# Kernel tuning notes

Hardware: AMD Instinct MI355X
Metric: run time of the kernel (lower is better)

Reference implementation:

```python
"""Two-layer hybrid streaming-encoder trunk with parallel head groups (Hymba-style).

Each layer uses Gemma-2 sandwich RMSNorm. The token-mixing sub-layer starts from one
normalised input and one combined input projection. Its columns are split between
  * a gated DeltaNet head group: short causal conv on q/k/v, per-head decay,
    delta-rule state computed chunkwise, gated per-head RMSNorm output;
  * a multi-head latent attention head group: low-rank q and kv compression,
    decoupled rotary key shared by all heads, block-causal chunk mask.
The two group outputs are concatenated and passed through one output projection.
The channel mixer is a dense squared-ReLU MLP.

Inputs : x (BATCH, SEQ, D_MODEL) float32, positions (BATCH, SEQ) int32,
         per-layer parameters stacked along a leading DEPTH axis.
Output : (BATCH, SEQ, D_MODEL)
"""
import jax, jax.numpy as jnp
from jax import lax
import numpy as np

D_MODEL = 1024
BATCH = 2
SEQ = 8192
DEPTH = 2

CHUNK = 64
Q_BLOCK = 128
NORM_EPS = 1e-6

GDN_HEADS = 4
GDN_HEAD_DIM = 128
GDN_WIDTH = GDN_HEADS * GDN_HEAD_DIM
CONV_WIDTH = 4

MLA_HEADS = 8
MLA_NOPE_DIM = 64
MLA_ROPE_DIM = 32
MLA_V_DIM = 64
MLA_Q_RANK = 256
MLA_KV_RANK = 128
MLA_WIDTH = MLA_HEADS * MLA_V_DIM
ROPE_THETA = 10000.0

MIX_WIDTH = GDN_WIDTH + MLA_WIDTH
D_FF = 4 * D_MODEL

IN_SIZES = (GDN_WIDTH, GDN_WIDTH, GDN_WIDTH, GDN_WIDTH, GDN_HEADS, GDN_HEADS,
            MLA_Q_RANK, MLA_KV_RANK, MLA_ROPE_DIM)
IN_WIDTH = 4 * GDN_WIDTH + 2 * GDN_HEADS + MLA_Q_RANK + MLA_KV_RANK + MLA_ROPE_DIM


def rms_norm(x, gain):
    xf = x.astype(jnp.float32)
    y = xf * lax.rsqrt(jnp.mean(xf * xf, axis=-1, keepdims=True) + NORM_EPS)
    return (y * gain.astype(jnp.float32)).astype(x.dtype)


def l2_norm(x):
    xf = x.astype(jnp.float32)
    return xf * lax.rsqrt(jnp.sum(xf * xf, axis=-1, keepdims=True) + NORM_EPS)


def causal_depthwise_conv(x, w):
    k = w.shape[0]
    return lax.conv_general_dilated(
        x, w[:, None, :].astype(x.dtype), window_strides=(1,), padding=[(k - 1, 0)],
        dimension_numbers=("NWC", "WIO", "NWC"), feature_group_count=x.shape[-1])


def rope_angles(positions):
    inv_freq = ROPE_THETA ** (-jnp.arange(0, MLA_ROPE_DIM, 2, dtype=jnp.float32) / MLA_ROPE_DIM)
    ang = positions.astype(jnp.float32)[..., None] * inv_freq
    return jnp.cos(ang), jnp.sin(ang)


def apply_rope(x, cos, sin):
    xf = x.astype(jnp.float32)
    x1, x2 = jnp.split(xf, 2, axis=-1)
    return jnp.concatenate([x1 * cos - x2 * sin, x2 * cos + x1 * sin], axis=-1).astype(x.dtype)


def gated_delta_rule(q, k, v, beta, log_a):
    """Chunkwise gated delta rule (float32).
    S_t = a_t (I - beta_t k_t k_t^T) S_{t-1} + beta_t k_t v_t^T,  o_t = S_t^T q_t.
    q, k: (B,S,H,Dk); v: (B,S,H,Dv); beta, log_a: (B,S,H). Returns (B,S,H,Dv)."""
    b, s, h, dk = q.shape
    dv = v.shape[-1]
    n = s // CHUNK

    def chunks(t):
        t = t.reshape((b, n, CHUNK, h) + t.shape[3:])
        return jnp.moveaxis(t, 3, 1)

    q, k, v = chunks(q), chunks(k), chunks(v)
    beta, log_a = chunks(beta), chunks(log_a)
    g = jnp.cumsum(log_a, axis=-1)
    idx = jnp.arange(CHUNK)
    strict = idx[:, None] > idx[None, :]
    causal = idx[:, None] >= idx[None, :]
    gdiff = g[..., :, None] - g[..., None, :]
    decay_strict = jnp.exp(jnp.where(strict, gdiff, -jnp.inf))
    decay_causal = jnp.exp(jnp.where(causal, gdiff, -jnp.inf))

    k_beta = k * beta[..., None]
    a_mat = jnp.einsum("bhnid,bhnjd->bhnij", k_beta, k) * decay_strict
    eye = jnp.eye(CHUNK, dtype=jnp.float32)
    t_inv = lax.linalg.triangular_solve(eye + a_mat, jnp.broadcast_to(eye, a_mat.shape),
                                        left_side=True, lower=True)
    u = t_inv @ (v * beta[..., None])
    w = t_inv @ (k_beta * jnp.exp(g)[..., None])
    p = jnp.einsum("bhnid,bhnjd->bhnij", q, k) * decay_causal
    q_dec = q * jnp.exp(g)[..., None]
    g_last = g[..., -1]
    k_dec = k * jnp.exp(g_last[..., None] - g)[..., None]

    def step(state, xs):
        q_c, k_c, u_c, w_c, p_c, gl = xs
        v_new = u_c - jnp.einsum("bhcd,bhde->bhce", w_c, state)
        o = (jnp.einsum("bhcd,bhde->bhce", q_c, state)
             + jnp.einsum("bhij,bhje->bhie", p_c, v_new))
        state = state * jnp.exp(gl)[..., None, None] + jnp.einsum("bhcd,bhce->bhde", k_c, v_new)
        return state, o

    xs = tuple(jnp.moveaxis(t, 2, 0) for t in (q_dec, k_dec, u, w, p, g_last))
    state0 = jnp.zeros((b, h, dk, dv), jnp.float32)
    _, o = lax.scan(step, state0, xs)
    return jnp.transpose(o, (1, 0, 3, 2, 4)).reshape(b, s, h, dv)


def gated_deltanet_group(q, k, v, gate, a_logit, b_logit, conv_w, a_log, dt_bias, out_norm):
    bsz, s, _ = q.shape
    qkv = jax.nn.silu(causal_depthwise_conv(jnp.concatenate([q, k, v], axis=-1), conv_w))
    q, k, v = jnp.split(qkv, 3, axis=-1)
    q = l2_norm(q.reshape(bsz, s, GDN_HEADS, GDN_HEAD_DIM)) * (GDN_HEAD_DIM ** -0.5)
    k = l2_norm(k.reshape(bsz, s, GDN_HEADS, GDN_HEAD_DIM))
    v = v.reshape(bsz, s, GDN_HEADS, GDN_HEAD_DIM).astype(jnp.float32)
    beta = jax.nn.sigmoid(b_logit.astype(jnp.float32))
    log_a = -jnp.exp(a_log.astype(jnp.float32)) * jax.nn.softplus(
        a_logit.astype(jnp.float32) + dt_bias.astype(jnp.float32))
    o = gated_delta_rule(q, k, v, beta, log_a)
    g = jax.nn.silu(gate.astype(jnp.float32)).reshape(bsz, s, GDN_HEADS, GDN_HEAD_DIM)
    o = rms_norm(o, out_norm) * g
    return o.reshape(bsz, s, GDN_WIDTH).astype(gate.dtype)


def mla_group(c_q, c_kv, k_rope, cos, sin, q_norm, w_q_up, kv_norm, w_kv_up):
    b, s, _ = c_q.shape
    dqk = MLA_NOPE_DIM + MLA_ROPE_DIM
    q = (rms_norm(c_q, q_norm) @ w_q_up).reshape(b, s, MLA_HEADS, dqk)
    q_nope, q_rope = q[..., :MLA_NOPE_DIM], q[..., MLA_NOPE_DIM:]
    kv = (rms_norm(c_kv, kv_norm) @ w_kv_up).reshape(b, s, MLA_HEADS, MLA_NOPE_DIM + MLA_V_DIM)
    k_nope, v = kv[..., :MLA_NOPE_DIM], kv[..., MLA_NOPE_DIM:]
    q_rope = apply_rope(q_rope, cos[:, :, None, :], sin[:, :, None, :])
    k_rope = apply_rope(k_rope, cos, sin)
    q = jnp.concatenate([q_nope, q_rope], axis=-1)
    k = jnp.concatenate(
        [k_nope, jnp.broadcast_to(k_rope[:, :, None, :], (b, s, MLA_HEADS, MLA_ROPE_DIM))], axis=-1)
    scale = dqk ** -0.5
    n_blk = s // Q_BLOCK
    q_blocks = jnp.moveaxis(q.reshape(b, n_blk, Q_BLOCK, MLA_HEADS, dqk), 1, 0)
    key_chunk = jnp.arange(s) // CHUNK

    def attend(xs):
        q_b, blk = xs
        q_chunk = (blk * Q_BLOCK + jnp.arange(Q_BLOCK)) // CHUNK
        scores = jnp.einsum("bqhd,bkhd->bhqk", q_b, k,
                            preferred_element_type=jnp.float32) * scale
        mask = key_chunk[None, :] <= q_chunk[:, None]
        probs = jax.nn.softmax(jnp.where(mask, scores, -jnp.inf), axis=-1).astype(v.dtype)
        return jnp.einsum("bhqk,bkhd->bqhd", probs, v)

    o = lax.map(attend, (q_blocks, jnp.arange(n_blk)))
    return jnp.moveaxis(o, 0, 1).reshape(b, s, MLA_WIDTH)


def setup_inputs(seed: int = 0) -> dict:
    key = jax.random.key(seed)
    ks = jax.random.split(key, 20)
    f32 = jnp.float32

    def normal(k, shape, fan_in):
        return jax.random.normal(k, shape, f32) * (fan_in ** -0.5)

    def gain(k, shape):
        return 1.0 + 0.1 * jax.random.normal(k, shape, f32)

    x = jax.random.normal(ks[0], (BATCH, SEQ, D_MODEL), f32)
    offsets = jax.random.randint(ks[1], (BATCH, 1), 0, 4096)
    positions = (offsets + jnp.arange(SEQ)[None, :]).astype(jnp.int32)
    a_log = jnp.log(jax.random.uniform(ks[2], (DEPTH, GDN_HEADS), f32, 1.0, 16.0))
    dt = jnp.exp(jax.random.uniform(ks[3], (DEPTH, GDN_HEADS), f32,
                                    float(np.log(1e-3)), float(np.log(1e-1))))
    dt_bias = dt + jnp.log(-jnp.expm1(-dt))
    return {
        "x": x,
        "positions": positions,
        "mix_pre_norm": gain(ks[4], (DEPTH, D_MODEL)),
        "w_in": normal(ks[5], (DEPTH, D_MODEL, IN_WIDTH), D_MODEL),
        "conv_w": normal(ks[6], (DEPTH, CONV_WIDTH, 3 * GDN_WIDTH), CONV_WIDTH),
        "a_log": a_log,
        "dt_bias": dt_bias,
        "gdn_out_norm": gain(ks[7], (DEPTH, GDN_HEAD_DIM)),
        "q_norm": gain(ks[8], (DEPTH, MLA_Q_RANK)),
        "w_q_up": normal(ks[9], (DEPTH, MLA_Q_RANK, MLA_HEADS * (MLA_NOPE_DIM + MLA_ROPE_DIM)), MLA_Q_RANK),
        "kv_norm": gain(ks[10], (DEPTH, MLA_KV_RANK)),
        "w_kv_up": normal(ks[11], (DEPTH, MLA_KV_RANK, MLA_HEADS * (MLA_NOPE_DIM + MLA_V_DIM)), MLA_KV_RANK),
        "w_out": normal(ks[12], (DEPTH, MIX_WIDTH, D_MODEL), MIX_WIDTH),
        "mix_post_norm": gain(ks[13], (DEPTH, D_MODEL)),
        "ffn_pre_norm": gain(ks[14], (DEPTH, D_MODEL)),
        "w_up": normal(ks[15], (DEPTH, D_MODEL, D_FF), D_MODEL),
        "w_down": normal(ks[16], (DEPTH, D_FF, D_MODEL), D_FF),
        "ffn_post_norm": gain(ks[17], (DEPTH, D_MODEL)),
    }


def reference(x, positions, mix_pre_norm, w_in, conv_w, a_log, dt_bias, gdn_out_norm,
              q_norm, w_q_up, kv_norm, w_kv_up, w_out, mix_post_norm,
              ffn_pre_norm, w_up, w_down, ffn_post_norm):
    cos, sin = rope_angles(positions)
    offsets = [int(o) for o in np.cumsum(IN_SIZES)[:-1]]
    for l in range(DEPTH):
        h = rms_norm(x, mix_pre_norm[l])
        proj = h @ w_in[l]
        gq, gk, gv, gg, ga, gb, cq, ckv, kr = jnp.split(proj, offsets, axis=-1)
        o_gdn = gated_deltanet_group(gq, gk, gv, gg, ga, gb, conv_w[l], a_log[l],
                                     dt_bias[l], gdn_out_norm[l])
        o_mla = mla_group(cq, ckv, kr, cos, sin, q_norm[l], w_q_up[l], kv_norm[l], w_kv_up[l])
        mixed = jnp.concatenate([o_gdn.astype(x.dtype), o_mla.astype(x.dtype)], axis=-1) @ w_out[l]
        x = x + rms_norm(mixed, mix_post_norm[l])
        h = rms_norm(x, ffn_pre_norm[l])
        f = jnp.square(jax.nn.relu(h @ w_up[l])) @ w_down[l]
        x = x + rms_norm(f, ffn_post_norm[l])
    return x
```

## Files before the change

### kernel.hip

```cpp
#include <hip/hip_runtime.h>
#include <cstdio>
#include <cstdint>
namespace pg8 {
#define PG8_LAS __attribute__((address_space(3)))
typedef unsigned short bf16_t;
typedef short bf16x8 __attribute__((ext_vector_type(8)));
typedef float f32x4 __attribute__((ext_vector_type(4)));
typedef unsigned u32x4 __attribute__((ext_vector_type(4)));
constexpr int BM = 256, BK = 64, HALF = 128, HTB = HALF * BK * 2  , STAGE_BYTES = 8 * HTB, NXCD = 8, WGM = 8;

__host__ __device__ __forceinline__ int lds_byte(int r, int c) { const int st = (r >> 4) * 2 + (c >> 5), rr = r & 15, cc = c & 31, ob = rr * 64 + cc * 2; return st * 1024 + (ob ^ (((ob >> 9) & 1) << 5)); }
__host__ __device__ __forceinline__ void stage_rc(int b, int& R, int& C) { const int st = b / 1024, sb = b % 1024, swz = sb ^ (((sb >> 9) & 1) << 5); R = (st >> 1) * 16 + swz / 64; C = (st & 1) * 32 + (swz % 64) / 2; }
__host__ __device__ __forceinline__ int perm32(int rho) { const int n = rho >> 4, i = rho & 15; return 8 * (i >> 2) + 4 * n + (i & 3); }

struct Unit { int pm, pn; };
struct Gemm { const bf16_t* A; const bf16_t* Bt; int M, N, K; };

struct StaticOrder {
    int nM, nN, nwg, G, c;
    __host__ __device__ __forceinline__ void init(int M, int N, int G_, int c_) { nM = M / BM; nN = N / BM; nwg = nM * nN; G = G_; c = c_; }
    __host__ __device__ __forceinline__ bool next(int i, Unit& u) const {
        const long L = (long)i * G + c; if (L >= nwg) return false;
        int wgid = (int)L; { const int q = nwg / NXCD, r = nwg % NXCD, xcd = wgid % NXCD, off = wgid / NXCD; wgid = (xcd < r ? xcd * (q + 1) : r * (q + 1) + (xcd - r) * q) + off; }
        const int nig = WGM * nN, gid = wgid / nig, fm = gid * WGM, gsz = (nM - fm) < WGM ? (nM - fm) : WGM;
// ... 779 lines not shown
#pragma unroll
        for (int s = 0; s < 4; ++s) acc = __builtin_amdgcn_mfma_f32_32x32x16_bf16(*(const GLAS bf16x8*)(Ar + 16 * s), *(const GLAS bf16x8*)(Br + 8 * ((2 * s + hi) ^ px)), acc, 0, 0, 0);
        unsigned char* up = ub + OFF_U + (ib * 4 + dvb) * 2048 + lane * 32;
        *(bf16x8*)up = pack8(acc, 0); *(bf16x8*)(up + 16) = pack8(acc, 8);
    }
    {
        const int dkb = wave >> 1, ib = wave & 1;
        const GLAS unsigned short* Ar = KBGt + (32 * dkb + r32) * VTP; const int px = (2 * dkb + (r32 >> 4)) & 7; const GLAS unsigned short* Br = Tb + (32 * ib + r32) * TP + 8 * hi;
        f32x16 acc = f32x16{};
#pragma unroll
        for (int s = 0; s < 4; ++s) acc = __builtin_amdgcn_mfma_f32_32x32x16_bf16(*(const GLAS bf16x8*)(Ar + 8 * ((2 * s + hi) ^ px)), *(const GLAS bf16x8*)(Br + 16 * s), acc, 0, 0, 0);
#pragma unroll
        for (int r = 0; r < 16; ++r) acc[r] = -acc[r];
        const int fb = (ib * 4 + dkb) * 2;
        *(bf16x8*)(ub + OFF_W + fb * 1024 + lane * 16) = pack8(acc, 0); *(bf16x8*)(ub + OFF_W + (fb + 1) * 1024 + lane * 16) = pack8(acc, 8);
    }
    __syncthreads();
}

constexpr int OBUF_OFF = 2 * DMA_BYTES, OBP = 136, OBUF_BYTES = 64 * OBP * 2, SCAN_LDS = OBUF_OFF + 2 * OBUF_BYTES;
template <int MODE>
__device__ __forceinline__ void scan_bh(int bh, const unsigned char* ops, const unsigned short* GG, unsigned short* CAT, char* shm, int tid_in) {
    int tid_ = tid_in; asm volatile("" : "+v"(tid_));
    const int tid = tid_, lane = tid & 63, wave = __builtin_amdgcn_readfirstlane(tid >> 6), r32 = lane & 31, hi = lane >> 5;
    const int b = bh >> 2, h = bh & 3;
    const unsigned lds0 = (unsigned)(uintptr_t)shm;
    const unsigned char* ub0 = ops + (size_t)(bh * 128) * UNIT_BYTES;
#define GDN_DMA(n, bufi) do { const unsigned char* src_ = ub0 + (size_t)(n) * UNIT_BYTES + wave * 1024 + lane * 16; const unsigned dst_ = lds0 + (bufi) * DMA_BYTES + wave * 1024; \
        _Pragma("unroll") for (int x_ = 0; x_ < 7; ++x_) glds16(src_ + x_ * 8192, (unsigned)__builtin_amdgcn_readfirstlane(dst_ + x_ * 8192)); } while (0)
#define GDN_DMA14(n, bufi) do { const unsigned char* src_ = ub0 + (size_t)(n) * UNIT_BYTES + (wave & 3) * 1024 + lane * 16; const unsigned dst_ = lds0 + (bufi) * DMA_BYTES + (wave & 3) * 1024; \
        _Pragma("unroll") for (int x_ = 0; x_ < 14; ++x_) glds16(src_ + x_ * 4096, (unsigned)__builtin_amdgcn_readfirstlane(dst_ + x_ * 4096)); } while (0)
    const int ptk = 16 * (wave & 3) + (lane >> 2), pcol = 32 * (lane & 3);
    const unsigned short* gg0 = GG + ((size_t)b * 8192) * 512 + h * 128; unsigned short* cat0 = CAT + ((size_t)b * 8192) * 1024 + h * 128;
    f32x16 St[4];
#pragma unroll
    for (int d = 0; d < 4; ++d) St[d] = f32x16{};
    u32x4 uraw[2][2] = {}; float gl = 0.f;
    GDN_DMA(0, 0);
    if (wave < 4) {
#pragma unroll
        for (int ib = 0; ib < 2; ++ib) { const unsigned char* up = ub0 + OFF_U + (ib * 4 + wave) * 2048 + lane * 32; uraw[ib][0] = *(const u32x4*)up; uraw[ib][1] = *(const u32x4*)(up + 16); }
        gl = *(const float*)(ub0 + OFF_SC);
    }
    for (int n = 0; n <= 128; ++n) {
        asm volatile("s_waitcnt vmcnt(0) lgkmcnt(0)\n\ts_barrier" ::: "memory");
        if (wave < 4) {
            if (n == 128) break;
            if (MODE & 8) continue;
            const GLAS char* buf = (const GLAS char*)(shm) + (n & 1) * DMA_BYTES + lane * 16;
            const float glc = gl;
            f32x16 vacc[2], oacc[2];
#pragma unroll
            for (int ib = 0; ib < 2; ++ib) { oacc[ib] = f32x16{};
#pragma unroll
                for (int r = 0; r < 16; ++r) { const unsigned w = uraw[ib][r >> 3][(r & 7) >> 1]; vacc[ib][r] = __builtin_bit_cast(float, (r & 1) ? (w & 0xffff0000u) : (w << 16)); } }
            asm volatile("" : "+v"(vacc[0]), "+v"(vacc[1]));
            if (n + 1 < 128) { const unsigned char* ubn = ub0 + (size_t)(n + 1) * UNIT_BYTES;
#pragma unroll
                for (int ib = 0; ib < 2; ++ib) { const unsigned char* up = ubn + OFF_U + (ib * 4 + wave) * 2048 + lane * 32; uraw[ib][0] = *(const u32x4*)up; uraw[ib][1] = *(const u32x4*)(up + 16); }
                gl = *(const float*)(ubn + OFF_SC); }
            constexpr int SCAN_PF = 6;
            bf16x8 fr[SCAN_PF];
#define GDN_FOFF(i) ((i) < 32 ? (((i) & 1) ? OFF_Q : OFF_W) + ((i) >> 1) * 1024 \
                   : (i) < 48 ? OFF_KT + (((((i) - 32) & 3) * 2 + ((((i) - 32) >> 2) >> 1)) * 2 + ((((i) - 32) >> 2) & 1)) * 1024 \
                   : OFF_P + ((((i) - 48) % 3 == 0 ? 0 : ((i) - 48) % 3 == 1 ? 2 : 3) * 2 + ((i) - 48) / 3) * 1024)
#pragma unroll
            for (int j = 0; j < SCAN_PF; ++j) fr[j] = *(const GLAS bf16x8*)(buf + GDN_FOFF(j));
            bf16x8 Sb[4][2];
#pragma unroll
            for (int d = 0; d < 4; ++d) { Sb[d][0] = pack8(St[d], 0); Sb[d][1] = pack8(St[d], 8); }
            bf16x8 vb[2][2];
            __builtin_amdgcn_sched_barrier(0);
#pragma clang loop unroll(full)
            for (int i = 0; i < 54; ++i) {
                const bf16x8 af = fr[i % SCAN_PF];
                if (i + SCAN_PF < 54) fr[i % SCAN_PF] = *(const GLAS bf16x8*)(buf + GDN_FOFF(i + SCAN_PF));
                if (i < 32) { const int f = i >> 1, ib = f >> 3, d = (f >> 1) & 3, sx = f & 1;
                    if (i & 1) oacc[ib] = __builtin_amdgcn_mfma_f32_32x32x16_bf16(af, Sb[d][sx], oacc[ib], 0, 0, 0); else vacc[ib] = __builtin_amdgcn_mfma_f32_32x32x16_bf16(af, Sb[d][sx], vacc[ib], 0, 0, 0);
                    St[i >> 3][(i & 7) * 2] *= glc; St[i >> 3][(i & 7) * 2 + 1] *= glc;
                } else if (i < 48) {
                    if (i == 32) {
#pragma unroll
                        for (int ib = 0; ib < 2; ++ib) { vb[ib][0] = pack8(vacc[ib], 0); vb[ib][1] = pack8(vacc[ib], 8); } }
                    const int k = i - 32, d = k & 3, jb = (k >> 2) >> 1, sx = (k >> 2) & 1;
                    St[d] = __builtin_amdgcn_mfma_f32_32x32x16_bf16(af, vb[jb][sx], St[d], 0, 0, 0);
                } else { const int k = i - 48, w = k % 3, sx = k / 3;
                    if (w == 0) oacc[0] = __builtin_amdgcn_mfma_f32_32x32x16_bf16(af, vb[0][sx], oacc[0], 0, 0, 0);
                    else if (w == 1) oacc[1] = __builtin_amdgcn_mfma_f32_32x32x16_bf16(af, vb[0][sx], oacc[1], 0, 0, 0);
                    else oacc[1] = __builtin_amdgcn_mfma_f32_32x32x16_bf16(af, vb[1][sx], oacc[1], 0, 0, 0); }
                __builtin_amdgcn_sched_barrier(0);
            }
#undef GDN_FOFF
            GLAS unsigned short* ob = (GLAS unsigned short*)(shm + OBUF_OFF + (n & 1) * OBUF_BYTES) + 32 * wave + r32;
#pragma unroll
            for (int ib = 0; ib < 2; ++ib)
#pragma unroll
                for (int r = 0; r < 16; ++r) ob[(32 * ib + crow(r, hi)) * OBP] = (unsigned short)(cvtpk(oacc[ib][r], 0.f) & 0xffffu);
        } else {
            if (!(MODE & 4) && n + 1 < 128) GDN_DMA14(n + 1, (n + 1) & 1);
            if (n > 0 && !(MODE & 2)) {
                const GLAS unsigned short* ob = (const GLAS unsigned short*)(shm + OBUF_OFF + ((n - 1) & 1) * OBUF_BYTES) + ptk * OBP + pcol;
                u32x4 xr[4];
#pragma unroll
                for (int i = 0; i < 4; ++i) xr[i] = *(const GLAS u32x4*)(ob + 8 * i);
                float x[32]; float ss = 0.f;
#pragma unroll
                for (int i = 0; i < 32; ++i) { const unsigned w = xr[i >> 3][(i & 7) >> 1]; x[i] = __builtin_bit_cast(float, (i & 1) ? (w & 0xffff0000u) : (w << 16)); ss += x[i] * x[i]; }
                ss += __builtin_bit_cast(float, __builtin_amdgcn_ds_bpermute((lane ^ 1) << 2, __builtin_bit_cast(int, ss)));
                ss += __builtin_bit_cast(float, __builtin_amdgcn_ds_bpermute((lane ^ 2) << 2, __builtin_bit_cast(int, ss)));
                const float rs = rsqrtf(ss * (1.f / 128.f) + 1e-6f);
                unsigned short* op = cat0 + (size_t)((n - 1) * 64) * 1024 + ptk * 1024 + pcol;
#pragma unroll
                for (int i4 = 0; i4 < 4; ++i4) { u32x4 o;
#pragma unroll
                    for (int e = 0; e < 4; ++e) { const unsigned g = uraw[i4 >> 1][i4 & 1][e];
                        o[e] = cvtpk(x[8 * i4 + 2 * e] * rs * __builtin_bit_cast(float, g << 16), x[8 * i4 + 2 * e + 1] * rs * __builtin_bit_cast(float, g & 0xffff0000u)); }
                    if (!(MODE & 1)) *(u32x4*)(op + 8 * i4) = o; else asm volatile("" :: "v"(o)); }
            }
            if (n == 128) break;
            { const unsigned short* gp = gg0 + (size_t)(n * 64) * 512 + ptk * 512 + pcol;
#pragma unroll
              for (int i = 0; i < 4; ++i) uraw[i >> 1][i & 1] = *(const u32x4*)(gp + 8 * i); }
        }
    }
    asm volatile("s_waitcnt vmcnt(0) lgkmcnt(0)\n\ts_barrier" ::: "memory");
#undef GDN_DMA
#undef GDN_DMA14
}
#undef GLAS
}
__device__ __forceinline__ bf16* wsb(const Args& a, size_t off) { return (bf16*)(a.ws + off); }
__device__ __forceinline__ float* wsf(const Args& a, size_t off) { return (float*)(a.ws + off); }

__device__ __forceinline__ void p0_prologue(const Args& a, Frame& F) {
    LAS float* scr = (LAS float*)(F.lds + RING_OFF + F.wave * 16384);
    constexpr int I_IN = 16 * 80, I_Q = 4 * 24, I_KV = 2 * 32, I_O = 16 * 32, I_UP = 16 * 128, I_DN = 64 * 32, PER = I_IN + I_Q + I_KV + I_O + I_UP + I_DN;
    for (int repa_ = 0; repa_ < (PROBE_DUP == 501 ? 2 : 1); ++repa_)
    for (int it = F.gw; it < 2 * PER; it += F.NGW) {
        const int l = it / PER; int r = it % PER;
        if (r < I_IN) { p0_transpose_item(a.w_in + (size_t)l * 1024 * IN_W, 1024, IN_W, 80, wsb(a, WS_WIN + l * 5 * MiB), nullptr, 0, 0, scr, r, F.lane, MapWin()); continue; } r -= I_IN;
        if (r < I_Q) { p0_transpose_item(a.w_q_up + (size_t)l * 256 * 768, 256, 768, 24, wsb(a, WS_WQ + l * 384 * KiB), a.q_norm + l * 256, 256, 255, scr, r, F.lane, MapId()); continue; } r -= I_Q;
        if (r < I_KV) { p0_transpose_item(a.w_kv_up + (size_t)l * 128 * 1024, 128, 1024, 32, wsb(a, WS_WKV + l * 256 * KiB), a.kv_norm + l * 128, 128, 127, scr, r, F.lane, MapId()); continue; } r -= I_KV;
        if (r < I_O) { p0_transpose_item(a.w_out + (size_t)l * 1024 * 1024, 1024, 1024, 32, wsb(a, WS_WOUT + l * 2 * MiB), a.gdn_norm + l * 128, 512, 127, scr, r, F.lane, MapId()); continue; } r -= I_O;
        if (r < I_UP) { p0_transpose_item(a.w_up + (size_t)l * 1024 * FF, 1024, FF, 128, wsb(a, WS_WUP + l * 8 * MiB), nullptr, 0, 0, scr, r, F.lane, MapId()); continue; } r -= I_UP;
        p0_transpose_item(a.w_down + (size_t)l * FF * 1024, FF, 1024, 32, wsb(a, WS_WDN + l * 8 * MiB), nullptr, 0, 0, scr, r, F.lane, MapId());
    }
    float* ct = wsf(a, WS_COS); float* sn = wsf(a, WS_SIN);
    for (int i = F.gw * 64 + F.lane; i < M * 16; i += F.NGW * 64) {
        const int m = i >> 4, j = i & 15;
        const float inv = __builtin_amdgcn_exp2f(-(float)j * 0.8304820237218406f);
        const float ang = (float)a.pos[m] * inv;
        ct[i] = cosf(ang); sn[i] = sinf(ang);
    }
    for (int repb_ = 0; repb_ < (PROBE_DUP == 502 ? 2 : 1); ++repb_)
    for (int m = F.gw; m < M; m += 4 * F.NGW) rms_rows_to_bf16<4>(F.lane, a.x + (size_t)m * D, (size_t)F.NGW * D, a.mix_pre, wsb(a, WS_XN) + (size_t)m * D);
}
// ... 35 lines not shown
    constexpr int LPR = NCOL / 16, RPW = 64 / LPR;
    const int rl = F.lane / LPR, cl = F.lane % LPR;
#pragma unroll
    for (int it = 0; it < 256 / (RPW * NWAVES); ++it) {
        const int m = row0 + (it * NWAVES + F.wave) * RPW + rl;
        const bf16* src = REST + (size_t)m * 512 + coff + 16 * cl;
        const v4u a = *(const v4u*)src, b = *(const v4u*)(src + 8);
        float v[16]; float s = 0.f;
#pragma unroll
        for (int i = 0; i < 16; ++i) { const unsigned w = i < 8 ? a[i >> 1] : b[(i - 8) >> 1]; v[i] = __builtin_bit_cast(float, (i & 1) ? (w & 0xffff0000u) : (w << 16)); s += v[i] * v[i]; }
#pragma unroll
        for (int o = 1; o < LPR; o <<= 1) s += pg8::shx(s, F.lane, o);
        const float rs = rsqrtf(s * (1.f / NCOL) + EPS) * scale;
        v4u oa, ob;
#pragma unroll
        for (int i = 0; i < 4; ++i) { oa[i] = pk2(v[2 * i] * rs, v[2 * i + 1] * rs); ob[i] = pk2(v[8 + 2 * i] * rs, v[9 + 2 * i] * rs); }
        bf16* d = dst + (size_t)m * NCOL + 16 * cl;
        *(v4u*)d = oa; *(v4u*)(d + 8) = ob;
    }
}
__device__ __forceinline__ void gdn_prep_phase(const Args& a, Frame& F, int l, char* lds) {
    const int bh = F.vcu & 7, n0 = F.vcu >> 3, nstep = F.G >> 3;
    { const float* cw = a.conv_w + (size_t)l * 4 * 1536; LAS float* cwl = (LAS float*)(lds + gdn::L_CW); const int h = bh & 3;
      for (int i = F.tid; i < 1536; i += NWAVES * 64) { const int j = i / 384, ar = (i % 384) / 128, c = i % 128; cwl[i] = cw[j * 1536 + ar * 512 + h * 128 + c]; } }
    if (n0 < 128) gdn::prep_issue_raw(bh * 128 + n0, wsb(a, WS_GQ), wsb(a, WS_GK), wsb(a, WS_GV), lds, F.tid);
    for (int n = n0; n < 128; n += nstep)
        gdn::prep_unit(bh * 128 + n, wsb(a, WS_GQ), wsb(a, WS_GK), wsb(a, WS_GV), wsf(a, WS_BETA), wsf(a, WS_LOGA), a.conv_w + (size_t)l * 4 * 1536, a.ws + WS_OPS, lds, F.tid, n + nstep < 128 ? bh * 128 + n + nstep : -1);
}
constexpr int CW_QUEUE = 8192;
#ifndef PROBE_DUP
#define PROBE_DUP -1
#endif
__device__ __forceinline__ void p3_phase(const Args& a, Frame& F, int l, char* lds, volatile LAS unsigned* MISC, int rep = 0, bool do_scan = true, bool do_attn = true) {
    constexpr int SCAN_MODE = (PROBE_DUP >= 60 && PROBE_DUP < 76) ? (PROBE_DUP - 60) : 0;
    const int per = F.G >> 3, grp = F.vcu / per;
    if (do_scan && F.vcu % per == 0) { if (rep == 0) gdn::scan_bh<0>(grp, a.ws + WS_OPS, wsb(a, WS_GG), wsb(a, WS_CAT), lds, F.tid); else gdn::scan_bh<SCAN_MODE | 1>(grp, a.ws + WS_OPS, wsb(a, WS_GG), wsb(a, WS_CAT), lds, F.tid); }
    if (do_scan && F.vcu % per == 0 && rep == 0) return;
    if (0) gdn::scan_bh<0>(grp, a.ws + WS_OPS, wsb(a, WS_GG), wsb(a, WS_CAT), lds, F.tid);
    if (!do_attn) return;
    gu32* qbase = (gu32*)(a.ws + WS_CTL) + CW_QUEUE + (l + 2 * rep) * 8 * 64;
    for (int gi = 0; gi < 8; ++gi) {
        const int g = (grp + gi) & 7;
        for (;;) {
            const int tnow = F.wave * 64 + lane_now();
            if (tnow == 0) MISC[12] = __hip_atomic_fetch_add(qbase + g * 64, 1u, RLX_AGENT);
            __syncthreads();
            const unsigned idx = MISC[12];
            __syncthreads();
            if (idx >= 64u) break;
            const int bh = 2 * g + (int)(idx & 1u), qb = 31 - (int)(idx >> 1);
            constexpr int ATT_MODE = (PROBE_DUP >= 300 && PROBE_DUP < 428) ? (PROBE_DUP - 300) : 0;
            if (rep) att::attn_unit<ATT_MODE | 1>(bh >> 3, bh & 7, qb, wsb(a, WS_Q), wsb(a, WS_K), wsb(a, WS_V), wsb(a, WS_CAT), wsf(a, WS_COS), wsf(a, WS_SIN), lds, tnow); else
            att::attn_unit<0>(bh >> 3, bh & 7, qb, wsb(a, WS_Q), wsb(a, WS_K), wsb(a, WS_V), wsb(a, WS_CAT), wsf(a, WS_COS), wsf(a, WS_SIN), lds, tnow);
        }
    }
}
__device__ __forceinline__ void gdn_post_naive(const Args& a, Frame& F, int l) {
    const bf16* ORAW = wsb(a, WS_ORAW); const bf16* GG = wsb(a, WS_GG); bf16* CAT = wsb(a, WS_CAT);
    const float* on = a.gdn_norm + l * 128;
    for (int u = F.gw; u < M * 4; u += F.NGW) {
        const int m = u >> 2, h = u & 3;
        const size_t o = (size_t)m * 512 + h * 128 + F.lane;
        const float x0 = bf2f(ORAW[o]), x1 = bf2f(ORAW[o + 64]);
        const float r = rsqrtf(wave_sum(x0 * x0 + x1 * x1, F.lane) * (1.f / 128.f) + EPS);
        CAT[(size_t)m * 1024 + h * 128 + F.lane] = (bf16)f2bf(x0 * r * on[F.lane] * silu_f(bf2f(GG[o])));
        CAT[(size_t)m * 1024 + h * 128 + F.lane + 64] = (bf16)f2bf(x1 * r * on[F.lane + 64] * silu_f(bf2f(GG[o + 64])));
    }
}

#define VGPR_FENCE() asm volatile("" ::: "v0", "v1", "v2", "v3", "v4", "v5", "v6", "v7", "v8", "v9", "v10", "v11", "v12", "v13", "v14", "v15", "v16", "v17", "v18", "v19", "v20", "v21", "v22", "v23", "v24", "v25", "v26", "v27", "v28", "v29", "v30", "v31", "v32", "v33", "v34", "v35", "v36", "v37", "v38", "v39", "v40", "v41", "v42", "v43", "v44", "v45", "v46", "v47", "v48", "v49", "v50", "v51", "v52", "v53", "v54", "v55", "v56", "v57", "v58", "v59", "v60", "v61", "v62", "v63", "v64", "v65", "v66", "v67", "v68", "v69", "v70", "v71", "v72", "v73", "v74", "v75", "v76", "v77", "v78", "v79", "v80", "v81", "v82", "v83", "v84", "v85", "v86", "v87", "v88", "v89", "v90", "v91", "v92", "v93", "v94", "v95", "v96", "v97", "v98", "v99", "v100", "v101", "v102", "v103", "v104", "v105", "v106", "v107", "v108", "v109", "v110", "v111", "v112", "v113", "v114", "v115", "v116", "v117", "v118", "v119", "v120", "v121", "v122", "v123", "v124", "v125", "v126", "v127", "v128", "v129", "v130", "v131", "v132", "v133", "v134", "v135", "v136", "v137", "v138", "v139", "v140", "v141", "v142", "v143", "v144", "v145", "v146", "v147", "v148", "v149", "v150", "v151", "v152", "v153", "v154", "v155", "v156", "v157", "v158", "v159", "v160", "v161", "v162", "v163", "v164", "v165", "v166", "v167", "v168", "v169", "v170", "v171", "v172", "v173", "v174", "v175", "v176", "v177", "v178", "v179", "v180", "v181", "v182", "v183", "v184", "v185", "v186", "v187", "v188", "v189", "v190", "v191", "v192", "v193", "v194", "v195", "v196", "v197", "v198", "v199", "v200", "v201", "v202", "v203", "v204", "v205", "v206", "v207", "v208", "v209", "v210", "v211", "v212", "v213", "v214", "v215", "v216", "v217", "v218", "v219", "v220", "v221", "v222", "v223", "v224", "v225", "v226", "v227", "v228", "v229", "v230", "v231", "v232", "v233", "v234", "v235", "v236", "v237", "v238", "v239", "v240", "v241", "v242", "v243")
__device__ __forceinline__ void frame_init(Frame& F, LAS unsigned char* ldsb) {
// ... 39 lines not shown
            pg8::gemm_phase<EP, pg8::StaticOrder, true>(F.lds + RING_OFF, g, S, E, F.tid);
        }
        SEAM(pb + 0);
        for (int rep2_ = 0; rep2_ < (PROBE_DUP == 101 ? 2 : 1); ++rep2_) {
        for (int r3_ = 0; r3_ < (PROBE_DUP == 111 ? 2 : 1); ++r3_)
        if (IN(pb + 1)) LAUNDER mla_side(a, F, l);
        for (int r4_ = 0; r4_ < (PROBE_DUP == 112 ? 2 : 1); ++r4_)
        if (IN(pb + 1)) LAUNDER {
            pg8::StaticOrder S; S.init(M, 768, F.G, (int)blockIdx.x);
            { pg8::Unit u; for (int i = 0; S.next(i, u); ++i) norm_panel<256>(F, wsb(a, WS_REST), R_CQ, QSCALE, wsb(a, WS_CQN), u.pm * 256); }
            S.init(M, 1024, F.G, (int)blockIdx.x);
            { pg8::Unit u; for (int i = 0; S.next(i, u); ++i) norm_panel<128>(F, wsb(a, WS_REST), R_CKV, 1.f, wsb(a, WS_CKVN), u.pm * 256); }
            VM_WAIT(); __syncthreads();
        }
        for (int r5_ = 0; r5_ < (PROBE_DUP == 113 ? 2 : 1); ++r5_)
        if (IN(pb + 1)) LAUNDER {
            pg8::Gemm g{wsb(a, WS_CQN), wsb(a, WS_WQ + l * 384 * KiB), M, 768, 256}; pg8::StaticOrder S; S.init(M, 768, F.G, (int)blockIdx.x);
            typedef pg8::EpiPk<0, 0, false> EP; EP E{wsb(a, WS_Q), nullptr, nullptr, nullptr, nullptr, 768, nullptr};
            pg8::gemm_phase<EP, pg8::StaticOrder, true>(F.lds + RING_OFF, g, S, E, F.tid);
        }
        for (int r6_ = 0; r6_ < (PROBE_DUP == 115 ? 2 : 1); ++r6_)
        if (IN(pb + 1)) LAUNDER {
            pg8::Gemm g{wsb(a, WS_CKVN), wsb(a, WS_WKV + l * 256 * KiB), M, 1024, 128}; pg8::StaticOrder S; S.init(M, 1024, F.G, (int)blockIdx.x);
            typedef pg8::EpiPk<2, 0, false> EP; EP E{wsb(a, WS_K), wsb(a, WS_V), nullptr, nullptr, nullptr, 0, nullptr};
            pg8::gemm_phase<EP, pg8::StaticOrder, true>(F.lds + RING_OFF, g, S, E, F.tid);
        }
        }
        SEAM(pb + 1);
        for (int rep_ = 0; rep_ < (PROBE_DUP == 102 ? 2 : 1); ++rep_)
        if (IN(pb + 2)) LAUNDER gdn_prep_phase(a, F, l, (char*)lds + RING_OFF);
        SEAM(pb + 2);
        if (IN(pb + 3)) LAUNDER p3_phase(a, F, l, (char*)lds + RING_OFF, (volatile LAS unsigned*)((LAS unsigned char*)lds + MISC_OFF));
        SEAM(pb + 3);
        if (PROBE_DUP == 5 || PROBE_DUP == 50 || PROBE_DUP == 51 || (PROBE_DUP >= 60 && PROBE_DUP < 76) || (PROBE_DUP >= 300 && PROBE_DUP < 428)) { LAUNDER p3_phase(a, F, l, (char*)lds + RING_OFF, (volatile LAS unsigned*)((LAS unsigned char*)lds + MISC_OFF), 1, PROBE_DUP != 51 && PROBE_DUP < 300, PROBE_DUP == 5 || PROBE_DUP == 51 || PROBE_DUP >= 300); SEAM(pb + 3); }
        if (IN(pb + 4)) LAUNDER {
            pg8::Gemm g{wsb(a, WS_CAT), wsb(a, WS_WOUT + l * 2 * MiB), M, 1024, 1024}; pg8::StaticOrder S; S.init(M, 1024, F.G, (int)blockIdx.x);
            unsigned* ctlw = (unsigned*)(a.ws + WS_CTL);
            pg8::PanelRms st1{wsf(a, WS_XCH) + (size_t)(l * 4 + 0) * 65536, ctlw + CW_SEAM + (l * 4 + 0) * SEAM_BANK, ctlw + CW_TMO, EPS};
            pg8::PanelRms st2{wsf(a, WS_XCH) + (size_t)(l * 4 + 1) * 65536, ctlw + CW_SEAM + (l * 4 + 1) * SEAM_BANK, ctlw + CW_TMO, EPS};
            pg8::EpiRmsResRms E{l == 0 ? (const void*)a.x : (const void*)((const char*)a.out + 32 * MiB), l == 0 ? (void*)a.out : (void*)(a.ws + WS_R3), wsb(a, WS_XN), a.mix_post + l * D, a.ffn_pre + l * D, st1, st2, l, 1};
            pg8::gemm_phase<pg8::EpiRmsResRms, pg8::StaticOrder, false>(F.lds + RING_OFF, g, S, E, F.tid);
        }
        if (PROBE_DUP == 104) { SEAM(pb + 3); LAUNDER {
            pg8::Gemm g{wsb(a, WS_CAT), wsb(a, WS_WOUT + l * 2 * MiB), M, 1024, 1024}; pg8::StaticOrder S; S.init(M, 1024, F.G, (int)blockIdx.x);
            unsigned* ctlw = (unsigned*)(a.ws + WS_CTL);
            pg8::PanelRms st1{wsf(a, WS_XCH) + (size_t)(l * 4 + 0) * 65536, ctlw + CW_SEAM + (8 + l * 4 + 0) * SEAM_BANK, ctlw + CW_TMO, EPS};
            pg8::PanelRms st2{wsf(a, WS_XCH) + (size_t)(l * 4 + 1) * 65536, ctlw + CW_SEAM + (8 + l * 4 + 1) * SEAM_BANK, ctlw + CW_TMO, EPS};
            pg8::EpiRmsResRms E{a.x, wsf(a, WS_Q), wsb(a, WS_OPSX), a.mix_post + l * D, a.ffn_pre + l * D, st1, st2, 0, 0};
            pg8::gemm_phase<pg8::EpiRmsResRms, pg8::StaticOrder, false>(F.lds + RING_OFF, g, S, E, F.tid); } }
        if (PROBE_DUP == 114) { SEAM(pb + 3); LAUNDER {
            pg8::Gemm g{wsb(a, WS_CAT), wsb(a, WS_WOUT + l * 2 * MiB), M, 1024, 1024}; pg8::StaticOrder S; S.init(M, 1024, F.G, (int)blockIdx.x);
            pg8::EpiF32 E{wsf(a, WS_Q), 1024};
            pg8::gemm_phase<pg8::EpiF32, pg8::StaticOrder, false>(F.lds + RING_OFF, g, S, E, F.tid); } }
        SEAM(pb + 4);
        for (int rep_ = 0; rep_ < (PROBE_DUP == 105 ? 2 : 1); ++rep_)
        if (IN(pb + 5)) LAUNDER {
            pg8::Gemm g{wsb(a, WS_XN), wsb(a, WS_WUP + l * 8 * MiB), M, FF, 1024}; pg8::StaticOrder S; S.init(M, FF, F.G, (int)blockIdx.x);
            typedef pg8::EpiPk<0, 2, false> EP; EP E{wsb(a, WS_H), nullptr, nullptr, nullptr, nullptr, FF, nullptr};
            pg8::gemm_phase<EP, pg8::StaticOrder, true>(F.lds + RING_OFF, g, S, E, F.tid);
        }
        SEAM(pb + 5);
        if (PROBE_DUP == 400) { SEAM(pb + 5); SEAM(pb + 5); SEAM(pb + 5); SEAM(pb + 5); }
        if (IN(pb + 6)) LAUNDER {
            pg8::Gemm g{wsb(a, WS_H), wsb(a, WS_WDN + l * 8 * MiB), M, 1024, FF}; pg8::StaticOrder S; S.init(M, 1024, F.G, (int)blockIdx.x);
            unsigned* ctlw = (unsigned*)(a.ws + WS_CTL);
            pg8::PanelRms st1{wsf(a, WS_XCH) + (size_t)(l * 4 + 2) * 65536, ctlw + CW_SEAM + (l * 4 + 2) * SEAM_BANK, ctlw + CW_TMO, EPS};
            pg8::PanelRms st2{wsf(a, WS_XCH) + (size_t)(l * 4 + 3) * 65536, ctlw + CW_SEAM + (l * 4 + 3) * SEAM_BANK, ctlw + CW_TMO, EPS};
// ... 44 lines not shown
```

Baseline: 1.834 ms.

## Software-pipeline GDN scan with register-staged loads and double-buffered unit prefetch

```diff
diff --git a/kernel.hip b/kernel.hip
--- a/kernel.hip
+++ b/kernel.hip
@@ -835,40 +835,37 @@
         _Pragma("unroll") for (int x_ = 0; x_ < 14; ++x_) glds16(src_ + x_ * 4096, (unsigned)__builtin_amdgcn_readfirstlane(dst_ + x_ * 4096)); } while (0)
     const int ptk = 16 * (wave & 3) + (lane >> 2), pcol = 32 * (lane & 3);
     const unsigned short* gg0 = GG + ((size_t)b * 8192) * 512 + h * 128; unsigned short* cat0 = CAT + ((size_t)b * 8192) * 1024 + h * 128;
-    f32x16 St[4];
-#pragma unroll
-    for (int d = 0; d < 4; ++d) St[d] = f32x16{};
-    u32x4 uraw[2][2] = {}; float gl = 0.f;
     GDN_DMA(0, 0);
+    asm volatile("s_waitcnt vmcnt(0)" ::: "memory");
     if (wave < 4) {
-#pragma unroll
-        for (int ib = 0; ib < 2; ++ib) { const unsigned char* up = ub0 + OFF_U + (ib * 4 + wave) * 2048 + lane * 32; uraw[ib][0] = *(const u32x4*)up; uraw[ib][1] = *(const u32x4*)(up + 16); }
-        gl = *(const float*)(ub0 + OFF_SC);
-    }
-    for (int n = 0; n <= 128; ++n) {
-        asm volatile("s_waitcnt vmcnt(0) lgkmcnt(0)\n\ts_barrier" ::: "memory");
-        if (wave < 4) {
-            if (n == 128) break;
-            if (MODE & 8) continue;
-            const GLAS char* buf = (const GLAS char*)(shm) + (n & 1) * DMA_BYTES + lane * 16;
-            const float glc = gl;
-            f32x16 vacc[2], oacc[2];
-#pragma unroll
-            for (int ib = 0; ib < 2; ++ib) { oacc[ib] = f32x16{};
-#pragma unroll
-                for (int r = 0; r < 16; ++r) { const unsigned w = uraw[ib][r >> 3][(r & 7) >> 1]; vacc[ib][r] = __builtin_bit_cast(float, (r & 1) ? (w & 0xffff0000u) : (w << 16)); } }
-            asm volatile("" : "+v"(vacc[0]), "+v"(vacc[1]));
-            if (n + 1 < 128) { const unsigned char* ubn = ub0 + (size_t)(n + 1) * UNIT_BYTES;
-#pragma unroll
-                for (int ib = 0; ib < 2; ++ib) { const unsigned char* up = ubn + OFF_U + (ib * 4 + wave) * 2048 + lane * 32; uraw[ib][0] = *(const u32x4*)up; uraw[ib][1] = *(const u32x4*)(up + 16); }
-                gl = *(const float*)(ubn + OFF_SC); }
+      u32x4 UA[2][2], UB[2][2]; float GA, GB;
+      f32x16 St[4];
+#pragma unroll
+      for (int d = 0; d < 4; ++d) St[d] = f32x16{};
+#define GDN_GLD16(dst, ptr) asm volatile("global_load_dwordx4 %0, %1, off" : "=v"(dst) : "v"(ptr))
+#define GDN_GLD4(dst, ptr) asm volatile("global_load_dword %0, %1, off" : "=v"(dst) : "v"(ptr))
+#define GDN_ULOAD(U, G, unit) do { const unsigned char* ubn_ = ub0 + (size_t)(unit) * UNIT_BYTES; \
+        _Pragma("unroll") for (int ib = 0; ib < 2; ++ib) { const unsigned char* up_ = ubn_ + OFF_U + (ib * 4 + wave) * 2048 + lane * 32; GDN_GLD16(U[ib][0], up_); GDN_GLD16(U[ib][1], up_ + 16); } \
+        { const unsigned char* gp_ = ubn_ + OFF_SC; GDN_GLD4(G, gp_); } } while (0)
+#define GDN_UWAIT(N, U, G) asm volatile("s_waitcnt vmcnt(" #N ")" : "+v"(U[0][0]), "+v"(U[0][1]), "+v"(U[1][0]), "+v"(U[1][1]), "+v"(G))
+#define GDN_UNPACK(U) do { _Pragma("unroll") for (int ib = 0; ib < 2; ++ib) { _Pragma("unroll") for (int r = 0; r < 16; ++r) { const unsigned w = U[ib][r >> 3][(r & 7) >> 1]; vacc[ib][r] = __builtin_bit_cast(float, (r & 1) ? (w & 0xffff0000u) : (w << 16)); } } } while (0)
+      GDN_ULOAD(UA, GA, 0); GDN_ULOAD(UB, GB, 1);
+      auto cstep = [&](const int n, u32x4 (&U)[2][2], float& G) __attribute__((always_inline)) {
+        if (!(MODE & 8)) {
+            f32x16 vacc[2], oacc[2]; float glc;
+            oacc[0] = f32x16{}; oacc[1] = f32x16{};
+            GDN_UWAIT(5, U, G);
+            GDN_UNPACK(U); glc = G; asm volatile("" : "+v"(vacc[0]), "+v"(vacc[1]), "+v"(glc));
+            GDN_ULOAD(U, G, n + 2 < 128 ? n + 2 : 127);
             constexpr int SCAN_PF = 6;
             bf16x8 fr[SCAN_PF];
 #define GDN_FOFF(i) ((i) < 32 ? (((i) & 1) ? OFF_Q : OFF_W) + ((i) >> 1) * 1024 \
                    : (i) < 48 ? OFF_KT + (((((i) - 32) & 3) * 2 + ((((i) - 32) >> 2) >> 1)) * 2 + ((((i) - 32) >> 2) & 1)) * 1024 \
                    : OFF_P + ((((i) - 48) % 3 == 0 ? 0 : ((i) - 48) % 3 == 1 ? 2 : 3) * 2 + ((i) - 48) / 3) * 1024)
-#pragma unroll
-            for (int j = 0; j < SCAN_PF; ++j) fr[j] = *(const GLAS bf16x8*)(buf + GDN_FOFF(j));
+            const unsigned bufa = (unsigned)(uintptr_t)(shm) + (n & 1) * DMA_BYTES + lane * 16;
+#define GDN_LDFR(dst, i) asm volatile("ds_read_b128 %0, %1 offset:%2" : "=v"(dst) : "v"(bufa), "i"(GDN_FOFF(i)))
+#pragma unroll
+            for (int j = 0; j < SCAN_PF; ++j) { if (!(MODE & 16)) GDN_LDFR(fr[j], j); else fr[j] = bf16x8{}; }
             bf16x8 Sb[4][2];
 #pragma unroll
             for (int d = 0; d < 4; ++d) { Sb[d][0] = pack8(St[d], 0); Sb[d][1] = pack8(St[d], 8); }
@@ -876,8 +873,8 @@
             __builtin_amdgcn_sched_barrier(0);
 #pragma clang loop unroll(full)
             for (int i = 0; i < 54; ++i) {
+                asm volatile("s_waitcnt lgkmcnt(%1)" : "+v"(fr[i % SCAN_PF]) : "i"(53 - i < SCAN_PF - 1 ? 53 - i : SCAN_PF - 1));
                 const bf16x8 af = fr[i % SCAN_PF];
-                if (i + SCAN_PF < 54) fr[i % SCAN_PF] = *(const GLAS bf16x8*)(buf + GDN_FOFF(i + SCAN_PF));
                 if (i < 32) { const int f = i >> 1, ib = f >> 3, d = (f >> 1) & 3, sx = f & 1;
                     if (i & 1) oacc[ib] = __builtin_amdgcn_mfma_f32_32x32x16_bf16(af, Sb[d][sx], oacc[ib], 0, 0, 0); else vacc[ib] = __builtin_amdgcn_mfma_f32_32x32x16_bf16(af, Sb[d][sx], vacc[ib], 0, 0, 0);
                     St[i >> 3][(i & 7) * 2] *= glc; St[i >> 3][(i & 7) * 2 + 1] *= glc;
@@ -891,40 +888,77 @@
                     if (w == 0) oacc[0] = __builtin_amdgcn_mfma_f32_32x32x16_bf16(af, vb[0][sx], oacc[0], 0, 0, 0);
                     else if (w == 1) oacc[1] = __builtin_amdgcn_mfma_f32_32x32x16_bf16(af, vb[0][sx], oacc[1], 0, 0, 0);
                     else oacc[1] = __builtin_amdgcn_mfma_f32_32x32x16_bf16(af, vb[1][sx], oacc[1], 0, 0, 0); }
+                if (i + SCAN_PF < 54 && !(MODE & 16)) GDN_LDFR(fr[i % SCAN_PF], i + SCAN_PF);
                 __builtin_amdgcn_sched_barrier(0);
             }
+#undef GDN_LDFR
 #undef GDN_FOFF
             GLAS unsigned short* ob = (GLAS unsigned short*)(shm + OBUF_OFF + (n & 1) * OBUF_BYTES) + 32 * wave + r32;
 #pragma unroll
             for (int ib = 0; ib < 2; ++ib)
 #pragma unroll
                 for (int r = 0; r < 16; ++r) ob[(32 * ib + crow(r, hi)) * OBP] = (unsigned short)(cvtpk(oacc[ib][r], 0.f) & 0xffffu);
-        } else {
-            if (!(MODE & 4) && n + 1 < 128) GDN_DMA14(n + 1, (n + 1) & 1);
-            if (n > 0 && !(MODE & 2)) {
-                const GLAS unsigned short* ob = (const GLAS unsigned short*)(shm + OBUF_OFF + ((n - 1) & 1) * OBUF_BYTES) + ptk * OBP + pcol;
-                u32x4 xr[4];
-#pragma unroll
-                for (int i = 0; i < 4; ++i) xr[i] = *(const GLAS u32x4*)(ob + 8 * i);
-                float x[32]; float ss = 0.f;
-#pragma unroll
-                for (int i = 0; i < 32; ++i) { const unsigned w = xr[i >> 3][(i & 7) >> 1]; x[i] = __builtin_bit_cast(float, (i & 1) ? (w & 0xffff0000u) : (w << 16)); ss += x[i] * x[i]; }
-                ss += __builtin_bit_cast(float, __builtin_amdgcn_ds_bpermute((lane ^ 1) << 2, __builtin_bit_cast(int, ss)));
-                ss += __builtin_bit_cast(float, __builtin_amdgcn_ds_bpermute((lane ^ 2) << 2, __builtin_bit_cast(int, ss)));
-                const float rs = rsqrtf(ss * (1.f / 128.f) + 1e-6f);
-                unsigned short* op = cat0 + (size_t)((n - 1) * 64) * 1024 + ptk * 1024 + pcol;
-#pragma unroll
-                for (int i4 = 0; i4 < 4; ++i4) { u32x4 o;
-#pragma unroll
-                    for (int e = 0; e < 4; ++e) { const unsigned g = uraw[i4 >> 1][i4 & 1][e];
-                        o[e] = cvtpk(x[8 * i4 + 2 * e] * rs * __builtin_bit_cast(float, g << 16), x[8 * i4 + 2 * e + 1] * rs * __builtin_bit_cast(float, g & 0xffff0000u)); }
-                    if (!(MODE & 1)) *(u32x4*)(op + 8 * i4) = o; else asm volatile("" :: "v"(o)); }
-            }
-            if (n == 128) break;
-            { const unsigned short* gp = gg0 + (size_t)(n * 64) * 512 + ptk * 512 + pcol;
-#pragma unroll
-              for (int i = 0; i < 4; ++i) uraw[i >> 1][i & 1] = *(const u32x4*)(gp + 8 * i); }
-        }
+        }
+      };
+#define GDN_SCAN_BAR() asm volatile("s_waitcnt lgkmcnt(0)\n\ts_barrier" ::: "memory")
+      for (int n = 0; n <= 128; n += 2) {
+        GDN_SCAN_BAR(); if (n == 128) break;
+        cstep(n, UA, GA);
+        GDN_SCAN_BAR();
+        cstep(n + 1, UB, GB);
+      }
+#undef GDN_SCAN_BAR
+    } else {
+      u32x4 gA[4], gB[4];
+      u32x4 R0[14], R1[14];
+      const unsigned char* rsrc = ub0 + (wave & 3) * 1024 + lane * 16;
+#pragma unroll
+      for (int x = 0; x < 14; ++x) { R0[x] = u32x4{}; R1[x] = u32x4{}; }
+#pragma unroll
+      for (int x = 0; x < 4; ++x) { gA[x] = u32x4{}; gB[x] = u32x4{}; }
+#define GDN_GLD16(dst, ptr) asm volatile("global_load_dwordx4 %0, %1, off" : "=v"(dst) : "v"(ptr))
+#define GDN_RLOAD(R, unit) do { const unsigned char* rp_ = rsrc + (size_t)(unit) * UNIT_BYTES; _Pragma("unroll") for (int x = 0; x < 14; ++x) GDN_GLD16(R[x], rp_ + x * 4096); } while (0)
+#define GDN_RWAIT(N, R) asm volatile("s_waitcnt vmcnt(" #N ")" : "+v"(R[0]), "+v"(R[1]), "+v"(R[2]), "+v"(R[3]), "+v"(R[4]), "+v"(R[5]), "+v"(R[6]), "+v"(R[7]), "+v"(R[8]), "+v"(R[9]), "+v"(R[10]), "+v"(R[11]), "+v"(R[12]), "+v"(R[13]))
+#define GDN_GWAIT(N, G) asm volatile("s_waitcnt vmcnt(" #N ")" : "+v"(G[0]), "+v"(G[1]), "+v"(G[2]), "+v"(G[3]))
+      GDN_RLOAD(R1, 1); GDN_RLOAD(R0, 2);
+#define GDN_POST_STEP(n, RW, GL, GU) do { \
+        asm volatile("s_waitcnt lgkmcnt(0)\n\ts_barrier" ::: "memory");       \
+        const bool steady_ = MODE == 0 && (n) >= 3;                         \
+        {                                                                      \
+            GLAS char* rdst_ = (GLAS char*)(shm) + (((n) + 1) & 1) * DMA_BYTES + (wave & 3) * 1024 + lane * 16; \
+            if (!steady_) asm volatile("s_waitcnt vmcnt(0)" ::: "memory");        \
+            GDN_RWAIT(30, RW);                                                  \
+            if ((n) + 1 < 128) { _Pragma("unroll") for (int x = 0; x < 14; ++x) *(GLAS u32x4*)(rdst_ + x * 4096) = RW[x]; } \
+            GDN_RLOAD(RW, (n) + 3 < 128 ? (n) + 3 : 127); } \
+        { const int gn_ = (n) < 128 ? (n) : 127; const unsigned short* gp_ = gg0 + (size_t)(gn_ * 64) * 512 + ptk * 512 + pcol;        \
+            _Pragma("unroll") for (int i = 0; i < 4; ++i) GDN_GLD16(GL[i], gp_ + 8 * i); } \
+        if ((n) > 0 && !(MODE & 2)) { \
+            if (!steady_) asm volatile("s_waitcnt vmcnt(0)" ::: "memory"); \
+            GDN_GWAIT(22, GU);                                                  \
+            const GLAS unsigned short* ob = (const GLAS unsigned short*)(shm + OBUF_OFF + (((n) - 1) & 1) * OBUF_BYTES) + ptk * OBP + pcol; \
+            u32x4 xr[4]; \
+            _Pragma("unroll") for (int i = 0; i < 4; ++i) xr[i] = *(const GLAS u32x4*)(ob + 8 * i); \
+            float x[32]; float ss = 0.f; \
+            _Pragma("unroll") for (int i = 0; i < 32; ++i) { const unsigned w = xr[i >> 3][(i & 7) >> 1]; x[i] = __builtin_bit_cast(float, (i & 1) ? (w & 0xffff0000u) : (w << 16)); ss += x[i] * x[i]; } \
+            ss += __builtin_bit_cast(float, __builtin_amdgcn_ds_bpermute((lane ^ 1) << 2, __builtin_bit_cast(int, ss))); \
+            ss += __builtin_bit_cast(float, __builtin_amdgcn_ds_bpermute((lane ^ 2) << 2, __builtin_bit_cast(int, ss))); \
+            const float rs = rsqrtf(ss * (1.f / 128.f) + 1e-6f); \
+            unsigned short* op = cat0 + (size_t)(((n) - 1) * 64) * 1024 + ptk * 1024 + pcol; \
+            _Pragma("unroll") for (int i4 = 0; i4 < 4; ++i4) { u32x4 o; \
+                _Pragma("unroll") for (int e = 0; e < 4; ++e) { const unsigned g = GU[i4][e]; \
+                    o[e] = cvtpk(x[8 * i4 + 2 * e] * rs * __builtin_bit_cast(float, g << 16), x[8 * i4 + 2 * e + 1] * rs * __builtin_bit_cast(float, g & 0xffff0000u)); } \
+                if (!(MODE & 1)) *(u32x4*)(op + 8 * i4) = o; else asm volatile("" :: "v"(o)); } } \
+        } while (0)
+      for (int n = 0; n <= 128; n += 2) {
+        GDN_POST_STEP(n, R1, gA, gB);
+        if (n == 128) break;
+        GDN_POST_STEP(n + 1, R0, gB, gA);
+      }
+#undef GDN_POST_STEP
+#undef GDN_GWAIT
+#undef GDN_RWAIT
+#undef GDN_RLOAD
+#undef GDN_GLD16
     }
     asm volatile("s_waitcnt vmcnt(0) lgkmcnt(0)\n\ts_barrier" ::: "memory");
 #undef GDN_DMA
@@ -1026,11 +1060,26 @@
 #define PROBE_DUP -1
 #endif
 __device__ __forceinline__ void p3_phase(const Args& a, Frame& F, int l, char* lds, volatile LAS unsigned* MISC, int rep = 0, bool do_scan = true, bool do_attn = true) {
-    constexpr int SCAN_MODE = (PROBE_DUP >= 60 && PROBE_DUP < 76) ? (PROBE_DUP - 60) : 0;
+    constexpr int SCAN_MODE = (PROBE_DUP >= 60 && PROBE_DUP < 76) ? (PROBE_DUP - 60) : (PROBE_DUP >= 600 && PROBE_DUP < 664) ? (PROBE_DUP - 600) : 0;
     const int per = F.G >> 3, grp = F.vcu / per;
     if (do_scan && F.vcu % per == 0) { if (rep == 0) gdn::scan_bh<0>(grp, a.ws + WS_OPS, wsb(a, WS_GG), wsb(a, WS_CAT), lds, F.tid); else gdn::scan_bh<SCAN_MODE | 1>(grp, a.ws + WS_OPS, wsb(a, WS_GG), wsb(a, WS_CAT), lds, F.tid); }
     if (do_scan && F.vcu % per == 0 && rep == 0) return;
     if (0) gdn::scan_bh<0>(grp, a.ws + WS_OPS, wsb(a, WS_GG), wsb(a, WS_CAT), lds, F.tid);
+    if (rep && (PROBE_DUP == 80 || PROBE_DUP == 81)) {
+        gu32* flag = (gu32*)(a.ws + WS_CTL) + CW_QUEUE + (l + 2 * rep) * 8 * 64 + 63;
+        if (F.vcu % per == 0) { __syncthreads(); if (F.wave * 64 + lane_now() == 0) __hip_atomic_fetch_add(flag, 1u, RLX_AGENT); return; }
+        if (PROBE_DUP == 80) {
+            typedef __attribute__((ext_vector_type(16))) float f16v; typedef __attribute__((ext_vector_type(8))) short b8v;
+            f16v c0 = {}, c1 = {}; b8v av = {1, 2, 3, 4, 5, 6, 7, 8}; asm volatile("" : "+v"(av));
+            while (__hip_atomic_load(flag, RLX_AGENT) < 8u) { for (int it = 0; it < 200; ++it) { c0 = __builtin_amdgcn_mfma_f32_32x32x16_bf16(av, av, c0, 0, 0, 0); c1 = __builtin_amdgcn_mfma_f32_32x32x16_bf16(av, av, c1, 0, 0, 0); } }
+            asm volatile("" :: "v"(c0), "v"(c1));
+        } else {
+            const unsigned char* src = (const unsigned char*)wsb(a, WS_K) + (size_t)(F.vcu & 31) * (1u << 20) + (F.wave * 64 + lane_now()) * 16; const unsigned dst = (unsigned)(uintptr_t)lds + F.wave * 1024;
+            int it = 0;
+            while (__hip_atomic_load(flag, RLX_AGENT) < 8u) { for (int k = 0; k < 8; ++k, ++it) { gdn::glds16(src + (size_t)(it & 63) * 8192, (unsigned)__builtin_amdgcn_readfirstlane(dst)); gdn::glds16(src + (size_t)(it & 63) * 8192 + 524288, (unsigned)__builtin_amdgcn_readfirstlane(dst + 8192)); asm volatile("s_waitcnt vmcnt(6)" ::: "memory"); } }
+            asm volatile("s_waitcnt vmcnt(0)" ::: "memory");
+        }
+        return; }
     if (!do_attn) return;
     gu32* qbase = (gu32*)(a.ws + WS_CTL) + CW_QUEUE + (l + 2 * rep) * 8 * 64;
     for (int gi = 0; gi < 8; ++gi) {
@@ -1136,7 +1185,7 @@
         SEAM(pb + 2);
         if (IN(pb + 3)) LAUNDER p3_phase(a, F, l, (char*)lds + RING_OFF, (volatile LAS unsigned*)((LAS unsigned char*)lds + MISC_OFF));
         SEAM(pb + 3);
-        if (PROBE_DUP == 5 || PROBE_DUP == 50 || PROBE_DUP == 51 || (PROBE_DUP >= 60 && PROBE_DUP < 76) || (PROBE_DUP >= 300 && PROBE_DUP < 428)) { LAUNDER p3_phase(a, F, l, (char*)lds + RING_OFF, (volatile LAS unsigned*)((LAS unsigned char*)lds + MISC_OFF), 1, PROBE_DUP != 51 && PROBE_DUP < 300, PROBE_DUP == 5 || PROBE_DUP == 51 || PROBE_DUP >= 300); SEAM(pb + 3); }
+        if (PROBE_DUP == 5 || PROBE_DUP == 50 || PROBE_DUP == 51 || (PROBE_DUP >= 60 && PROBE_DUP < 82) || (PROBE_DUP >= 600 && PROBE_DUP < 664) || (PROBE_DUP >= 300 && PROBE_DUP < 428)) { LAUNDER p3_phase(a, F, l, (char*)lds + RING_OFF, (volatile LAS unsigned*)((LAS unsigned char*)lds + MISC_OFF), 1, PROBE_DUP != 51 && (PROBE_DUP < 300 || PROBE_DUP >= 600), PROBE_DUP == 5 || PROBE_DUP == 51 || (PROBE_DUP >= 300 && PROBE_DUP < 428)); SEAM(pb + 3); }
         if (IN(pb + 4)) LAUNDER {
             pg8::Gemm g{wsb(a, WS_CAT), wsb(a, WS_WOUT + l * 2 * MiB), M, 1024, 1024}; pg8::StaticOrder S; S.init(M, 1024, F.G, (int)blockIdx.x);
             unsigned* ctlw = (unsigned*)(a.ws + WS_CTL);
```

Measured after the change: 1.672 ms. 1.1x faster.
